# Optimization experiments

Measured on AMD Instinct MI355X. Metric: run time of the kernel, lower is better.

## Reference

```python
import math
import jax
import jax.numpy as jnp
from jax import lax

D_MODEL = 1024
BATCH = 8
SEQ = 4096
DEPTH = 4

GRID_W = 64
CTX_LEN = 256
N_EVEN = (DEPTH + 1) // 2
N_ODD = DEPTH // 2
HEAD_DIM = 64
A_WIDTH = D_MODEL // 2
A_HEADS = A_WIDTH // HEAD_DIM
DECAY_LORA = 64
ICLR_LORA = 64
GATE_LORA = 128
A_IN = 3 * A_WIDTH + 2 * DECAY_LORA + 2 * ICLR_LORA + GATE_LORA
RWKV_GN_EPS = 64e-5
B_WIDTH = D_MODEL - A_WIDTH
B_Q_HEADS = B_WIDTH // HEAD_DIM
B_KV_HEADS = 2
B_GROUP = B_Q_HEADS // B_KV_HEADS
B_IN = (B_Q_HEADS + 2 * B_KV_HEADS) * HEAD_DIM
EVEN_IN = A_IN + B_IN
WINDOW = 128
BLOCK = 128
ROPE_THETA = 10000.0
MASK_VALUE = -1e30
HY_ORDER = 2
HY_EMB = 33
HY_BANDS = (HY_EMB - 1) // 2
HY_FFN = 64
HY_TARGET = 1e-2
HY_FAST_PCT = 0.3
HY_SLOW_PCT = 1.5
HY_MOD_SHIFT = 0.05
FFN_HIDDEN = 2816
NORM_EPS = 1e-6


def rms_norm(x, g):
    xf = x.astype(jnp.float32)
    xf = xf * lax.rsqrt(jnp.mean(jnp.square(xf), axis=-1, keepdims=True) + NORM_EPS)
    return (xf * g).astype(x.dtype)


def modulate(h, shift, scale):
    return h * (1.0 + scale) + shift


def neighbours(z):
    zp = jnp.pad(z, ((0, 0), (1, 1), (0, 0)))
    return zp[:, :-2], zp[:, 2:]


def dwconv3(z, w, b):
    prev, nxt = neighbours(z)
    return prev * w[0] + z * w[1] + nxt * w[2] + b


def token_shift(z, mu_prev, mu_next):
    prev, nxt = neighbours(z)
    return z + mu_prev * (prev - z) + mu_next * (nxt - z)


def axial_rope(n_tokens):
    rows = n_tokens // GRID_W
    row = jnp.repeat(jnp.arange(rows), GRID_W).astype(jnp.float32)
    col = jnp.tile(jnp.arange(GRID_W), rows).astype(jnp.float32)
    n_freq = HEAD_DIM // 4
    inv = ROPE_THETA ** (-jnp.arange(n_freq, dtype=jnp.float32) / n_freq)
    ang = jnp.concatenate([row[:, None] * inv, col[:, None] * inv], axis=-1)
    return jnp.cos(ang), jnp.sin(ang)


def apply_rope(x, cos, sin):
    half = HEAD_DIM // 2
    x1, x2 = x[..., :half], x[..., half:]
    cos = cos[None, :, None, :].astype(x.dtype)
    sin = sin[None, :, None, :].astype(x.dtype)
    return jnp.concatenate([x1 * cos - x2 * sin, x1 * sin + x2 * cos], axis=-1)


def softmax_with_sink(s, sink):
    m = jnp.maximum(jnp.max(s, axis=-1, keepdims=True), sink)
    e = jnp.exp(s - m)
    return e / (jnp.sum(e, axis=-1, keepdims=True) + jnp.exp(sink - m))


def attn_heads(pb):
    bsz, n = pb.shape[:2]
    nq = B_Q_HEADS * HEAD_DIM
    nk = B_KV_HEADS * HEAD_DIM
    q = pb[..., :nq].reshape(bsz, n, B_Q_HEADS, HEAD_DIM)
    k = pb[..., nq:nq + nk].reshape(bsz, n, B_KV_HEADS, HEAD_DIM)
    v = pb[..., nq + nk:].reshape(bsz, n, B_KV_HEADS, HEAD_DIM)
    return q, k, v


def window_attention(q, k, v, kc, vc, sink):
    bsz, n = q.shape[:2]
    nb = n // BLOCK
    scale = HEAD_DIM ** -0.5
    qb = q.reshape(bsz, nb, BLOCK, B_KV_HEADS, B_GROUP, HEAD_DIM).transpose(1, 0, 2, 3, 4, 5)

    def band(t):
        tp = jnp.pad(t, ((0, 0), (BLOCK, BLOCK), (0, 0), (0, 0)))
        tp = tp.reshape(bsz, nb + 2, BLOCK, B_KV_HEADS, HEAD_DIM)
        tb = jnp.concatenate([tp[:, :-2], tp[:, 1:-1], tp[:, 2:]], axis=2)
        return tb.transpose(1, 0, 2, 3, 4)

    kb, vb = band(k), band(v)
    qi = jnp.arange(BLOCK)[:, None]
    kj = jnp.arange(3 * BLOCK)[None, :]
    in_window = jnp.abs(kj - BLOCK - qi) <= WINDOW
    sink_g = sink.reshape(B_KV_HEADS, B_GROUP)[None, :, :, None, None].astype(jnp.float32)

    def one_block(args):
        blk, q_blk, k_blk, v_blk = args
        kpos = blk * BLOCK - BLOCK + kj
        valid = in_window & (kpos >= 0) & (kpos < n)
        s_loc = jnp.einsum('bqhgd,bkhd->bhgqk', q_blk, k_blk).astype(jnp.float32) * scale
        s_loc = jnp.where(valid, s_loc, MASK_VALUE)
        s_ctx = jnp.einsum('bqhgd,bkhd->bhgqk', q_blk, kc).astype(jnp.float32) * scale
        p = softmax_with_sink(jnp.concatenate([s_loc, s_ctx], axis=-1), sink_g).astype(v.dtype)
        o = jnp.einsum('bhgqk,bkhd->bqhgd', p[..., :3 * BLOCK], v_blk)
        return o + jnp.einsum('bhgqk,bkhd->bqhgd', p[..., 3 * BLOCK:], vc)

    out = lax.map(one_block, (jnp.arange(nb), qb, kb, vb))
    return out.transpose(1, 0, 2, 3, 4, 5).reshape(bsz, n, B_Q_HEADS * HEAD_DIM)


def context_attention(qc, kc, vc, sink):
    bsz, n = qc.shape[:2]
    qg = qc.reshape(bsz, n, B_KV_HEADS, B_GROUP, HEAD_DIM)
    s = jnp.einsum('bqhgd,bkhd->bhgqk', qg, kc).astype(jnp.float32) * (HEAD_DIM ** -0.5)
    sink_g = sink.reshape(B_KV_HEADS, B_GROUP)[None, :, :, None, None].astype(jnp.float32)
    p = softmax_with_sink(s, sink_g).astype(vc.dtype)
    return jnp.einsum('bhgqk,bkhd->bqhgd', p, vc).reshape(bsz, n, B_Q_HEADS * HEAD_DIM)


def rwkv7_inputs(za, ep):
    bsz, n = za.shape[:2]
    C = A_WIDTH
    r = za[..., :C]
    k = za[..., C:2 * C]
    v = za[..., 2 * C:3 * C]
    o = 3 * C
    wd = za[..., o:o + 2 * DECAY_LORA].reshape(bsz, n, 2, DECAY_LORA)
    o += 2 * DECAY_LORA
    ad = za[..., o:o + 2 * ICLR_LORA].reshape(bsz, n, 2, ICLR_LORA)
    o += 2 * ICLR_LORA
    gd = za[..., o:o + GATE_LORA]
    w_log = -jax.nn.softplus(-(ep['w0'] + jnp.einsum('btdr,drc->btdc', jnp.tanh(wd), ep['w2']))) - 0.5
    decay = jnp.exp(-jnp.exp(w_log.astype(jnp.float32)))
    a = jax.nn.sigmoid(ep['a0'] + jnp.einsum('btdr,drc->btdc', ad, ep['a2']))
    g = jax.nn.sigmoid(gd) @ ep['g2']
    kk = (k * ep['k_k']).astype(jnp.float32).reshape(bsz, n, A_HEADS, HEAD_DIM)
    kk = kk / jnp.maximum(jnp.sqrt(jnp.sum(kk * kk, axis=-1, keepdims=True)), 1e-12)
    kk = kk.reshape(bsz, n, C)
    k_dir = k[:, :, None, :] * (1.0 + (a - 1.0) * ep['k_a'])
    return {'r': r, 'decay': decay, 'k': k_dir, 'v': v, 'kk': kk, 'a': a, 'g': g}


def dir_layout(t):
    t = jnp.stack([t[:, :, 0], jnp.flip(t[:, :, 1], axis=1)], axis=0)
    _, bsz, n, _ = t.shape
    return t.reshape(2, bsz, n, A_HEADS, HEAD_DIM).transpose(2, 0, 1, 3, 4).astype(jnp.float32)


def shared_layout(t):
    return dir_layout(jnp.stack([t, t], axis=2))


def rwkv7_run(state0, inp):
    def step(S, xs):
        r_t, w_t, k_t, v_t, kk_t, a_t = xs
        sa = -jnp.einsum('dbhij,dbhj->dbhi', S, kk_t)
        S = S * w_t[..., None, :] + sa[..., None] * (kk_t * a_t)[..., None, :] + v_t[..., None] * k_t[..., None, :]
        return S, jnp.einsum('dbhij,dbhj->dbhi', S, r_t)

    xs = (shared_layout(inp['r']), dir_layout(inp['decay']), dir_layout(inp['k']),
          shared_layout(inp['v']), shared_layout(inp['kk']), dir_layout(inp['a']))
    S, ys = lax.scan(step, state0, xs)
    ys = ys.transpose(1, 2, 0, 3, 4)
    return S, ys[0] + jnp.flip(ys[1], axis=1)


def rwkv7_output(y, inp, ep, dtype):
    bsz, n = y.shape[:2]
    mu = jnp.mean(y, axis=-1, keepdims=True)
    var = jnp.var(y, axis=-1, keepdims=True)
    yn = ((y - mu) * lax.rsqrt(var + RWKV_GN_EPS)).reshape(bsz, n, A_WIDTH) * ep['ln_w'] + ep['ln_b']
    r = inp['r'].reshape(bsz, n, A_HEADS, HEAD_DIM)
    kd = inp['k'].reshape(bsz, n, 2, A_HEADS, HEAD_DIM)
    v = inp['v'].reshape(bsz, n, A_HEADS, HEAD_DIM)
    bonus = jnp.einsum('bthn,btdhn,hn->bth', r, kd, ep['r_k'])[..., None] * v
    return ((yn + bonus.reshape(bsz, n, A_WIDTH)) * inp['g']).astype(dtype)


def even_mixer(h_lat, h_ctx, ep, rope_cos, rope_sin, need_ctx):
    p_lat = h_lat @ ep['w_in']
    p_ctx = h_ctx @ ep['w_in']
    in_ctx = rwkv7_inputs(token_shift(p_ctx[..., :A_IN], ep['mu_prev'], ep['mu_next']), ep)
    in_lat = rwkv7_inputs(token_shift(p_lat[..., :A_IN], ep['mu_prev'], ep['mu_next']), ep)
    state0 = jnp.zeros((2, h_lat.shape[0], A_HEADS, HEAD_DIM, HEAD_DIM), jnp.float32)
    s_ctx, y_ctx = rwkv7_run(state0, in_ctx)
    _, y_lat = rwkv7_run(s_ctx, in_lat)
    a_lat = rwkv7_output(y_lat, in_lat, ep, h_lat.dtype)
    q_l, k_l, v_l = attn_heads(p_lat[..., A_IN:])
    q_c, k_c, v_c = attn_heads(p_ctx[..., A_IN:])
    q_l = apply_rope(rms_norm(q_l, ep['q_norm']), rope_cos, rope_sin)
    k_l = apply_rope(rms_norm(k_l, ep['k_norm']), rope_cos, rope_sin)
    k_c = rms_norm(k_c, ep['k_norm'])
    b_lat = window_attention(q_l, k_l, v_l, k_c, v_c, ep['sink'])
    out_lat = jnp.concatenate([a_lat, b_lat], axis=-1) @ ep['w_out']
    if not need_ctx:
        return out_lat, None
    a_ctx = rwkv7_output(y_ctx, in_ctx, ep, h_ctx.dtype)
    b_ctx = context_attention(rms_norm(q_c, ep['q_norm']), k_c, v_c, ep['sink'])
    out_ctx = jnp.concatenate([a_ctx, b_ctx], axis=-1) @ ep['w_out']
    return out_lat, out_ctx


def hyena_filter_spectra(n, op):
    t = jnp.linspace(0.0, 1.0, n, dtype=jnp.float32)[:, None]
    ang = 2.0 * math.pi * jnp.arange(n, dtype=jnp.float32)[:, None] / n
    f = jnp.linspace(1e-4, HY_BANDS - 1, HY_BANDS, dtype=jnp.float32)[None, :]
    z = jnp.concatenate([t, jnp.cos(f * ang), -jnp.sin(f * ang)], axis=-1)
    hdn = jnp.sin(op['f_freq'] * (z @ op['f_w1'] + op['f_b1']))
    hdn = jnp.sin(op['f_freq'] * (hdn @ op['f_w2'] + op['f_b2']))
    hdn = jnp.sin(op['f_freq'] * (hdn @ op['f_w3'] + op['f_b3']))
    h = (hdn @ op['f_out']).astype(jnp.float32).reshape(n, HY_ORDER, 2, D_MODEL)
    deltas = jnp.abs(jnp.linspace(math.log(HY_TARGET) / HY_SLOW_PCT, math.log(HY_TARGET) / HY_FAST_PCT,
                                  D_MODEL, dtype=jnp.float32))
    h = h * (jnp.exp(-t * deltas) + HY_MOD_SHIFT)[:, None, None, :]
    h_fwd, h_bwd = h[:, :, 0], h[:, :, 1]
    kern = jnp.concatenate([h_fwd[:1] + h_bwd[:1], h_fwd[1:],
                            jnp.zeros((1, HY_ORDER, D_MODEL), jnp.float32), jnp.flip(h_bwd[1:], axis=0)], axis=0)
    return jnp.fft.rfft(kern, axis=0)


def long_conv(u, kern_f, skip):
    n = u.shape[1]
    uf = jnp.fft.rfft(u.astype(jnp.float32), n=2 * n, axis=1)
    y = jnp.fft.irfft(uf * kern_f[None], n=2 * n, axis=1)[:, :n]
    return (y + u * skip).astype(u.dtype)
# ... rest of the reference not shown
```

## Files before the change

### kernel.hip

```cpp
#include <hip/hip_runtime.h>
#include <hip/hip_cooperative_groups.h>
#include <cstdio>
namespace cg = cooperative_groups;

typedef unsigned short bf16_t;
typedef short bf16x8 __attribute__((ext_vector_type(8)));
typedef float f32x4 __attribute__((ext_vector_type(4)));
typedef __bf16 bf16v2 __attribute__((ext_vector_type(2)));
#define DI __device__ __forceinline__
#ifndef PROBE_MASK
#define PROBE_MASK 0
#endif

constexpr int DM = 1024, NB = 8, SEQ = 4096, CTXL = 256, TPB = SEQ + CTXL, MROWS = NB * TPB;
constexpr int A_IN = 1920, EVEN_IN = 2688, PW = 2688, LW = 384, LOW = 2560, FF = 2816, FF2 = 5632, HY3 = 3072;
constexpr int NTHR = 512;
constexpr int TP = 264;
constexpr int LDS_BYTES = 256 * TP * 2;

enum { I_X = 0, I_C, I_CTX, I_CCTX, I_ADAW, I_ADAB, I_N1G, I_N2G, I_FUP, I_FCW, I_FCB, I_FDN,
       I_EWIN, I_EMUP, I_EMUN, I_EW0, I_EW2, I_EA0, I_EA2, I_EG2, I_EKK, I_EKA, I_ERK, I_ELNW, I_ELNB, I_EQN, I_EKN, I_ESINK, I_EWOUT,
       I_OWIN, I_OBIN, I_OCW, I_OCB, I_OFW1, I_OFB1, I_OFW2, I_OFB2, I_OFW3, I_OFB3, I_OFREQ, I_OFOUT, I_OSKIP, I_OWOUT, I_OBOUT, N_IN };

struct Params { const float* in[N_IN]; float* out; char* ws; };
struct DevP { const float* const* in; float* out; char* ws; bool dry; };

constexpr size_t OFF_XC = 0;
constexpr size_t OFF_MOD = OFF_XC + (size_t)NB * CTXL * DM * 4;
constexpr size_t OFF_HDNL = OFF_MOD + (size_t)4 * 9 * 6144 * 4;
constexpr size_t OFF_HDNC = OFF_HDNL + (size_t)2 * 4096 * 64 * 4;
constexpr size_t OFF_TW = OFF_HDNC + (size_t)2 * 256 * 64 * 4;
constexpr size_t OFF_ROPE = OFF_TW + (size_t)4096 * 8;
constexpr size_t OFF_KN = OFF_ROPE + (size_t)4096 * 32 * 8;
constexpr size_t OFF_WT = OFF_KN + (size_t)MROWS * 8 * 4;
constexpr size_t WT_WIN = 0, WT_LORA = 3145728, WT_WOUT = WT_LORA + 983040, WT_WUP = WT_WOUT + 1048576, WT_WDN = WT_WUP + 5767168, WT_END = WT_WDN + 2883584;
constexpr size_t OFF_H = OFF_WT + WT_END * 2;
constexpr size_t OFF_BIG = OFF_H + (size_t)MROWS * DM * 2;
constexpr size_t OFF_LO = OFF_BIG + (size_t)NB * HY3 * TPB * 2;
constexpr size_t WS_END = OFF_LO + (size_t)MROWS * LOW * 2;
constexpr size_t OFF_BAR = WS_END;
constexpr size_t OFF_WT2 = OFF_BAR + 16384;
constexpr size_t WS_END2 = OFF_WT2 + WT_END * 2;
constexpr size_t OFF_L = OFF_BIG + (size_t)MROWS * PW * 2;

DI float bf2f(bf16_t h) { return __uint_as_float(((unsigned)h) << 16); }
DI unsigned pack2(float a, float b) { bf16v2 v = {(__bf16)a, (__bf16)b}; return __builtin_bit_cast(unsigned, v); }
DI bf16_t f2bf(float a) { __bf16 v = (__bf16)a; return __builtin_bit_cast(bf16_t, v); }
DI float lo16(unsigned u) { return __uint_as_float(u << 16); }
DI float hi16(unsigned u) { return __uint_as_float(u & 0xffff0000u); }
DI float sigmoidf_(float x) { return 1.f / (1.f + __expf(-x)); }
DI float siluf_(float x) { return x / (1.f + __expf(-x)); }
DI float dpp_sum16(float x) {
  x += __builtin_bit_cast(float, __builtin_amdgcn_update_dpp(0, __builtin_bit_cast(int, x), 0x128, 0xf, 0xf, false));
  x += __builtin_bit_cast(float, __builtin_amdgcn_update_dpp(0, __builtin_bit_cast(int, x), 0x124, 0xf, 0xf, false));
  x += __builtin_bit_cast(float, __builtin_amdgcn_update_dpp(0, __builtin_bit_cast(int, x), 0x122, 0xf, 0xf, false));
  x += __builtin_bit_cast(float, __builtin_amdgcn_update_dpp(0, __builtin_bit_cast(int, x), 0x121, 0xf, 0xf, false));
  return x;
}
DI float bperm_xor(float v, int lane, int mask) {
  return __builtin_bit_cast(float, __builtin_amdgcn_ds_bpermute((lane ^ mask) << 2, __builtin_bit_cast(int, v)));
}
DI float sum16(float v) { return dpp_sum16(v); }
DI float wave_sum(float v, int lane) { v = dpp_sum16(v); v += bperm_xor(v, lane, 16); v += bperm_xor(v, lane, 32); return v; }
DI float* xrow(const DevP& p, int row, int& mi) {
  int b = row / TPB, s = row - b * TPB;
  if (s < CTXL) { mi = 8; return (float*)(p.ws + OFF_XC) + ((size_t)(b * CTXL + s)) * DM; }
  mi = b; return p.out + ((size_t)(b * SEQ + s - CTXL)) * DM;
}
DI bool prev_valid(int row) { int s = row % TPB; return s != 0 && s != CTXL; }
DI bool next_valid(int row) { int s = row % TPB; return s != CTXL - 1 && s != TPB - 1; }

constexpr int HT = 128 * 64;
DI const char* uni_ptr(const char* q) {
  unsigned lo = __builtin_amdgcn_readfirstlane((unsigned)(unsigned long long)q), hi = __builtin_amdgcn_readfirstlane((unsigned)((unsigned long long)q >> 32));
  return (const char*)(const __attribute__((address_space(1))) char*)(((unsigned long long)hi << 32) | lo);
}
DI const float* pin(const DevP& p, int i) { return (const float*)uni_ptr((const char*)p.in[i]); }
DI int lds_byte(int r, int c) { int st = (r >> 4) * 2 + (c >> 5), rr = r & 15, cc = c & 31, ob = rr * 64 + cc * 2; return st * 1024 + (ob ^ (((ob >> 9) & 1) << 5)); }
DI void stage_rc(int b, int& R, int& C) { int st = b / 1024, sb = b % 1024, swz = sb ^ (((sb >> 9) & 1) << 5); R = (st >> 1) * 16 + swz / 64; C = (st & 1) * 32 + (swz % 64) / 2; }

#define WAIT_V(n) asm volatile("s_waitcnt vmcnt(" #n ")" ::: "memory")
#define WAIT_L(n) asm volatile("s_waitcnt lgkmcnt(" #n ")" ::: "memory")
#define BAR __builtin_amdgcn_s_barrier()
#define SCHED __builtin_amdgcn_sched_barrier(0)

enum { M_RES = 0, M_LORA = 1, M_FFN = 2, M_EVEN = 3, M_ODD = 4 };

struct GemmCall {
  const bf16_t* A; int lda; int M; int ksk; int ksoff;
  const bf16_t* Bt; int K;
  const float* bias; const float* mod; int msel;
  const float* e0; const float* e1; const float* e2; const float* e3;
  bf16_t* o0; bf16_t* o1;
  int mode;
};

template <int MODE>
DI void gemm_tile(const DevP& p, bf16_t* shm, const GemmCall& g, int pm, int pn, const int tid_, const int bid_) {
  constexpr bool CONV = (MODE >= M_FFN);
  constexpr int S = (MODE == M_ODD) ? 248 : 254, HALO = (MODE == M_ODD) ? 4 : 1;
  const int tid = tid_;
  const int K = g.K;
  int arow0, brow0, brow1;
  if (CONV) arow0 = pm * S - HALO; else arow0 = pm * 256;
  if (MODE == M_FFN) { brow0 = pn * 128; brow1 = FF + pn * 128; } else { brow0 = pn * 256; brow1 = pn * 256 + 128; }
  unsigned aoffv, boffv;
  { int r, c; stage_rc(tid * 16, r, c); aoffv = (unsigned)(r * g.lda + c) * 2u; boffv = (unsigned)(r * K + c) * 2u; }
  const long abase0 = (long)arow0 * g.lda, bbase0 = (long)brow0 * K, bbase1 = (long)brow1 * K;
  const bf16_t* gA = g.A; const bf16_t* gB = g.Bt; const int ksk = g.ksk, ksoff = g.ksoff;
  const int wvu = __builtin_amdgcn_readfirstlane(tid >> 6);
#define SA(b, h) (shm + ((b) * 2 + (h)) * HT)
#define SB(b, h) (shm + (4 + (b) * 2 + (h)) * HT)
#define STAGE_A(P, h, kt) do { const int _k = (kt); \
    const char* _b0 = uni_ptr((const char*)(gA + abase0 + (long)(h) * 128 * g.lda + _k * 64 + (_k >= ksk ? ksoff : 0))); \
    const char* _b1 = uni_ptr(_b0 + (long)128 * g.lda); \
    unsigned _o0 = aoffv; asm volatile("" : "+v"(_o0)); \
    __builtin_amdgcn_global_load_lds((const unsigned*)(_b0 + (size_t)_o0), (unsigned*)((char*)(P) + wvu * 1024), 16, 0, 0); \
    __builtin_amdgcn_global_load_lds((const unsigned*)(_b1 + (size_t)_o0), (unsigned*)((char*)(P) + wvu * 1024 + 8192), 16, 0, 0); } while (0)
#define STAGE_B(P, h, kt) do { \
    const char* _b0 = uni_ptr((const char*)(gB + ((h) ? bbase1 : bbase0) + (kt) * 64)); \
    const char* _b1 = uni_ptr(_b0 + (long)128 * K); \
    unsigned _o0 = boffv; asm volatile("" : "+v"(_o0)); \
    __builtin_amdgcn_global_load_lds((const unsigned*)(_b0 + (size_t)_o0), (unsigned*)((char*)(P) + wvu * 1024), 16, 0, 0); \
    __builtin_amdgcn_global_load_lds((const unsigned*)(_b1 + (size_t)_o0), (unsigned*)((char*)(P) + wvu * 1024 + 8192), 16, 0, 0); } while (0)
#define LDA(dst, b, h) for (int m = 0; m < 4; ++m) for (int k = 0; k < 2; ++k) \
    dst[m][k] = *reinterpret_cast<const bf16x8*>((char*)SA(b, h) + lds_byte(wr * 64 + m * 16 + fr, k * 32 + fq * 8))
#define LDB(dst, b, h) for (int n = 0; n < 2; ++n) for (int k = 0; k < 2; ++k) \
    dst[n][k] = *reinterpret_cast<const bf16x8*>((char*)SB(b, h) + lds_byte(wc * 32 + n * 16 + fr, k * 32 + fq * 8))
#define MMA(ai, bj, At, Bx) do { __builtin_amdgcn_s_setprio(1); \
    for (int m = 0; m < 4; ++m) for (int n = 0; n < 2; ++n) for (int k = 0; k < 2; ++k) \
// ... 8 lines not shown
  STAGE_B(SB(0, 1), 1, 0); STAGE_A(SA(0, 1), 1, 0);
  if (wr == 1) BAR;
  WAIT_V(4); BAR;
  STAGE_B(SB(1, 0), 0, 1); STAGE_A(SA(1, 0), 0, 1); STAGE_B(SB(1, 1), 1, 1);
  WAIT_V(6); BAR;
  for (int t = 0; t < nt; t += 2) {
    const int t1 = t + 1, t2 = (t + 2 < nt) ? t + 2 : nt - 1, t3 = (t + 3 < nt) ? t + 3 : nt - 1;
    LDB(B0, 0, 0); SCHED; LDA(At, 0, 0); STAGE_A(SA(1, 1), 1, t1);
    WAIT_L(8); BAR; WAIT_L(0); MMA(0, 0, At, B0); BAR; SCHED;
    LDB(B1, 0, 1); STAGE_B(SB(0, 0), 0, t2);
    BAR; WAIT_L(0); MMA(0, 1, At, B1); BAR;
    LDA(At, 0, 1); STAGE_A(SA(0, 0), 0, t2);
    BAR; WAIT_L(0); MMA(1, 0, At, B0); BAR; SCHED;
    STAGE_B(SB(0, 1), 1, t2);
    WAIT_V(6); BAR; MMA(1, 1, At, B1); BAR;
    LDB(B0, 1, 0); SCHED; LDA(At, 1, 0); STAGE_A(SA(0, 1), 1, t2);
    WAIT_L(8); BAR; WAIT_L(0); MMA(0, 0, At, B0); BAR; SCHED;
    LDB(B1, 1, 1); STAGE_B(SB(1, 0), 0, t3);
    BAR; WAIT_L(0); MMA(0, 1, At, B1); BAR;
    LDA(At, 1, 1); STAGE_A(SA(1, 0), 0, t3);
    BAR; WAIT_L(0); MMA(1, 0, At, B0); BAR; SCHED;
    STAGE_B(SB(1, 1), 1, t3);
    WAIT_V(6); BAR; MMA(1, 1, At, B1); BAR;
  }
  WAIT_V(0);
  if (wr == 0) BAR;
#undef SA
#undef SB
#undef STAGE_A
#undef STAGE_B
#undef LDA
#undef LDB
#undef MMA
  if (PROBE_MASK != 0 && p.dry && MODE != M_RES) { __syncthreads(); return; }
  int te = tid; asm volatile("" : "+v"(te));
  const int ewr = te >> 8, ewc = (te >> 6) & 3, efr = te & 15, efq = (te & 63) >> 4;
  if (MODE == M_RES) {
    int mi; (void)xrow(p, pm * 256, mi);
    const float* gate = g.mod + mi * 6144 + g.msel * 1024;
    f32x4 gv[4], bb[4];
#pragma unroll
    for (int k = 0; k < 4; ++k) {
      const int col = pn * 256 + (k >> 1) * 128 + ewc * 32 + (k & 1) * 16 + efq * 4;
      gv[k] = *(const f32x4*)(gate + col);
      bb[k] = g.bias ? *(const f32x4*)(g.bias + col) : (f32x4){0.f, 0.f, 0.f, 0.f};
    }
#pragma unroll
    for (int ai = 0; ai < 2; ++ai)
#pragma unroll
      for (int mh = 0; mh < 4; mh += 2) {
        f32x4 xv[2][4]; float* xps[2];
#pragma unroll
        for (int m = 0; m < 2; ++m) {
          int mi2; xps[m] = xrow(p, pm * 256 + ai * 128 + ewr * 64 + (mh + m) * 16 + efr, mi2);
#pragma unroll
          for (int k = 0; k < 4; ++k) xv[m][k] = *(const f32x4*)(xps[m] + pn * 256 + (k >> 1) * 128 + ewc * 32 + (k & 1) * 16 + efq * 4);
        }
#pragma unroll
        for (int m = 0; m < 2; ++m)
#pragma unroll
          for (int k = 0; k < 4; ++k) {
            const f32x4 x = xv[m][k] + gv[k] * (acc[ai][k >> 1][mh + m][k & 1] + bb[k]);
            if (!p.dry) *(f32x4*)(xps[m] + pn * 256 + (k >> 1) * 128 + ewc * 32 + (k & 1) * 16 + efq * 4) = x;
          }
      }
    __syncthreads();
  } else if (MODE == M_LORA) {
    f32x4 cvs[4];
#pragma unroll
    for (int k = 0; k < 4; ++k) { const int col = pn * 256 + (k >> 1) * 128 + ewc * 32 + (k & 1) * 16 + efq * 4;
      cvs[k] = (f32x4){0.f, 0.f, 0.f, 0.f};
      if (col < 1024) cvs[k] = *(const f32x4*)(g.e0 + col); else if (col < 2048) cvs[k] = *(const f32x4*)(g.e1 + col - 1024); }
#pragma unroll
    for (int bj = 0; bj < 2; ++bj)
#pragma unroll
      for (int n = 0; n < 2; ++n) {
        const int col = pn * 256 + bj * 128 + ewc * 32 + n * 16 + efq * 4;
        const f32x4 cv = cvs[bj * 2 + n];
#pragma unroll
        for (int ai = 0; ai < 2; ++ai)
#pragma unroll
          for (int m = 0; m < 4; ++m) {
            const int row = pm * 256 + ai * 128 + ewr * 64 + m * 16 + efr;
            f32x4 a = acc[ai][bj][m][n];
            float o[4];
#pragma unroll
            for (int j = 0; j < 4; ++j) {
              float v = a[j] + cv[j];
              if (col < 1024) o[j] = 0.6065306597126334f * __builtin_amdgcn_rcpf(1.f + __expf(-v));
              else if (col < 2048) o[j] = __builtin_amdgcn_rcpf(1.f + __expf(-v));
              else o[j] = v;
            }
            uint2 pk = {pack2(o[0], o[1]), pack2(o[2], o[3])};
            *(uint2*)(g.o0 + (size_t)row * LOW + col) = pk;
          }
      }
    __syncthreads();
  } else {
    __syncthreads();
    bf16_t* T = shm;
#pragma unroll
    for (int bj = 0; bj < 2; ++bj)
#pragma unroll
      for (int n = 0; n < 2; ++n) {
        const int col = bj * 128 + ewc * 32 + n * 16 + efq * 4;
        f32x4 bv = {0.f, 0.f, 0.f, 0.f};
        if (MODE == M_ODD) bv = *(const f32x4*)(g.bias + pn * 256 + col);
#pragma unroll
        for (int ai = 0; ai < 2; ++ai)
// ... 67 lines not shown
            else if (col >= 1792 && col < 1920) z = sigmoidf_(z);
            o[e] = z;
          }
          uint4 pk = {pack2(o[0], o[1]), pack2(o[2], o[3]), pack2(o[4], o[5]), pack2(o[6], o[7])};
          if (col >= 1536 && col < 1920) *(uint4*)(g.o1 + (size_t)grow * LW + (col - 1536)) = pk;
          else *(uint4*)(g.o0 + (size_t)grow * PW + col) = pk;
        }
      }
    } else {
      const int rgs = te & 3, csub = te >> 2;
#pragma unroll 1
      for (int cp = 0; cp < 2; ++cp) {
        const int cl = cp * 128 + csub, col = pn * 256 + cl;
        const float w0 = g.e0[col], w1 = g.e0[HY3 + col], w2 = g.e0[2 * HY3 + col], cb = g.e1[col];
#pragma unroll 1
        for (int rg = rgs; rg < 31; rg += 4) {
          const int grow0 = pm * S + rg * 8;
          if (grow0 >= g.M) break;
          const int i0 = HALO + rg * 8;
          float tv[10];
#pragma unroll
          for (int q = 0; q < 10; ++q) tv[q] = bf2f(T[(i0 - 1 + q) * TP + cl]);
          const int b = grow0 / TPB, s0 = grow0 - b * TPB;
          if (s0 == 0 || s0 == CTXL) tv[0] = 0.f;
          if (s0 + 8 == CTXL || s0 + 8 == TPB) tv[9] = 0.f;
          float o[8];
#pragma unroll
          for (int q = 0; q < 8; ++q) o[q] = w0 * tv[q] + (w1 * tv[q + 1] + (w2 * tv[q + 2] + cb));
          uint4 pk = {pack2(o[0], o[1]), pack2(o[2], o[3]), pack2(o[4], o[5]), pack2(o[6], o[7])};
          *(uint4*)(g.o0 + ((size_t)(b * HY3 + col)) * TPB + s0) = pk;
        }
      }
    }
    __syncthreads();
  }
}

template <int MODE>
DI void gemm_phase(const DevP& p, bf16_t* shm, const GemmCall& g, int nM, int nN, const int tid_, const int bid_) {
  const int total = nM * nN, share = (total + 7) >> 3, xcd = bid_ & 7, lb = bid_ >> 3, nlb = (int)gridDim.x >> 3;
  const int lend = min((xcd + 1) * share, total), nig = 8 * nN;
  for (int L = xcd * share + lb; L < lend; L += nlb) {
    const int gid = L / nig, fm = gid * 8, gsz = min(nM - fm, 8), wi = L - gid * nig;
    gemm_tile<MODE>(p, shm, g, fm + wi % gsz, wi / gsz, tid_, bid_);
  }
}

DI void wconv(const float* src, int K, int N, bf16_t* dst, float* sh, const int tid_, const int bid_, const int nwk_) {
  const int tid = tid_, tk = K / 64, tn = N / 64, ntile = tk * tn;
  const int kk0 = tid >> 4, nn4 = (tid & 15) * 4;
  int it = bid_;
  f32x4 v0 = {0.f, 0.f, 0.f, 0.f}, v1 = v0;
  if (it < ntile) { const int k0 = (it / tn) * 64, n0 = (it % tn) * 64;
    v0 = *(const f32x4*)(src + (size_t)(k0 + kk0) * N + n0 + nn4); v1 = *(const f32x4*)(src + (size_t)(k0 + kk0 + 32) * N + n0 + nn4); }
  while (it < ntile) {
    const int k0 = (it / tn) * 64, n0 = (it % tn) * 64;
    sh[kk0 * 65 + nn4] = v0[0]; sh[kk0 * 65 + nn4 + 1] = v0[1]; sh[kk0 * 65 + nn4 + 2] = v0[2]; sh[kk0 * 65 + nn4 + 3] = v0[3];
    sh[(kk0 + 32) * 65 + nn4] = v1[0]; sh[(kk0 + 32) * 65 + nn4 + 1] = v1[1]; sh[(kk0 + 32) * 65 + nn4 + 2] = v1[2]; sh[(kk0 + 32) * 65 + nn4 + 3] = v1[3];
    __syncthreads();
    const int itn = it + nwk_;
    if (itn < ntile) { const int k1 = (itn / tn) * 64, n1 = (itn % tn) * 64;
      v0 = *(const f32x4*)(src + (size_t)(k1 + kk0) * N + n1 + nn4); v1 = *(const f32x4*)(src + (size_t)(k1 + kk0 + 32) * N + n1 + nn4); }
    { const int nn = tid >> 3, kp = (tid & 7) * 8;
      uint4 pk = {pack2(sh[kp * 65 + nn], sh[(kp + 1) * 65 + nn]), pack2(sh[(kp + 2) * 65 + nn], sh[(kp + 3) * 65 + nn]),
                  pack2(sh[(kp + 4) * 65 + nn], sh[(kp + 5) * 65 + nn]), pack2(sh[(kp + 6) * 65 + nn], sh[(kp + 7) * 65 + nn])};
      *(uint4*)(dst + (size_t)(n0 + nn) * K + k0 + kp) = pk; }
    __syncthreads();
    it = itn;
  }
}

DI void norm_phase(const DevP& p, int layer, int which, const int tid_, const int bid_) {
  const float* gw = pin(p, which ? I_N2G : I_N1G) + layer * DM;
  const float* mod = (const float*)(p.ws + OFF_MOD) + (size_t)layer * 9 * 6144;
  bf16_t* H = (bf16_t*)(p.ws + OFF_H);
  const int lane = tid_ & 63, gw_id = bid_ * 8 + (tid_ >> 6), nw = gridDim.x * 8;
  for (int row0 = gw_id; row0 < MROWS; row0 += 2 * nw) {
    const int row1 = row0 + nw; const bool has1 = row1 < MROWS;
    int mi0, mi1; const float* xp0 = xrow(p, row0, mi0); const float* xp1 = xrow(p, has1 ? row1 : row0, mi1);
    f32x4 v0[4], v1[4]; float ss0 = 0.f, ss1 = 0.f;
#pragma unroll
    for (int q = 0; q < 4; ++q) { v0[q] = *(const f32x4*)(xp0 + q * 256 + lane * 4); v1[q] = *(const f32x4*)(xp1 + q * 256 + lane * 4); }
#pragma unroll
    for (int q = 0; q < 4; ++q) { ss0 += v0[q][0] * v0[q][0] + v0[q][1] * v0[q][1] + v0[q][2] * v0[q][2] + v0[q][3] * v0[q][3];
                                  ss1 += v1[q][0] * v1[q][0] + v1[q][1] * v1[q][1] + v1[q][2] * v1[q][2] + v1[q][3] * v1[q][3]; }
    ss0 = wave_sum(ss0, lane); ss1 = wave_sum(ss1, lane);
    const float rstd0 = rsqrtf(ss0 * (1.f / DM) + 1e-6f), rstd1 = rsqrtf(ss1 * (1.f / DM) + 1e-6f);
    const float* sh0 = mod + mi0 * 6144 + (which ? 3 : 0) * 1024; const float* sh1 = mod + mi1 * 6144 + (which ? 3 : 0) * 1024;
#pragma unroll
    for (int q = 0; q < 4; ++q) {
      const int c = q * 256 + lane * 4;
      const f32x4 gg = *(const f32x4*)(gw + c);
      { const f32x4 s1 = *(const f32x4*)(sh0 + 1024 + c), s0 = *(const f32x4*)(sh0 + c); float o[4];
#pragma unroll
        for (int j = 0; j < 4; ++j) o[j] = v0[q][j] * rstd0 * gg[j] * (1.f + s1[j]) + s0[j];
        uint2 pk = {pack2(o[0], o[1]), pack2(o[2], o[3])};
        *(uint2*)(H + (size_t)row0 * DM + c) = pk; }
      if (has1) { const f32x4 s1 = *(const f32x4*)(sh1 + 1024 + c), s0 = *(const f32x4*)(sh1 + c); float o[4];
#pragma unroll
        for (int j = 0; j < 4; ++j) o[j] = v1[q][j] * rstd1 * gg[j] * (1.f + s1[j]) + s0[j];
        uint2 pk = {pack2(o[0], o[1]), pack2(o[2], o[3])};
        *(uint2*)(H + (size_t)row1 * DM + c) = pk; }
    }
  }
}

DI void phase_setup(const DevP& p, char* shmc, const int tid_, const int bid_) {
  const int tid = tid_;
  const size_t gtid = (size_t)bid_ * NTHR + tid, gn = (size_t)gridDim.x * NTHR;
  { const f32x4* s = (const f32x4*)pin(p, I_X); f32x4* d = (f32x4*)p.out; const size_t n = (size_t)NB * SEQ * DM / 4;
    { size_t i = gtid;
      for (; i + 3 * gn < n; i += 4 * gn) { const f32x4 a0 = s[i], a1 = s[i + gn], a2 = s[i + 2 * gn], a3 = s[i + 3 * gn]; d[i] = a0; d[i + gn] = a1; d[i + 2 * gn] = a2; d[i + 3 * gn] = a3; }
      for (; i < n; i += gn) d[i] = s[i]; }
    const f32x4* s2 = (const f32x4*)pin(p, I_CTX); f32x4* d2 = (f32x4*)(p.ws + OFF_XC); const size_t n2 = (size_t)NB * CTXL * DM / 4;
    for (size_t i = gtid; i < n2; i += gn) d2[i] = s2[i]; }
  { float2* tw = (float2*)(p.ws + OFF_TW);
    for (size_t i = gtid; i < 4096; i += gn) { float sn, cs; sincospif((float)i / 4096.f, &sn, &cs); tw[i] = make_float2(cs, -sn); }
    float2* rp = (float2*)(p.ws + OFF_ROPE);
    for (size_t i = gtid; i < 4096 * 32; i += gn) { int t = (int)(i >> 5), f = (int)(i & 31); float pos = (f < 16) ? (float)(t / 64) : (float)(t % 64);
      float inv = powf(10000.f, -(float)(f & 15) / 16.f); float a = pos * inv; rp[i] = make_float2(cosf(a), sinf(a)); } }
  { float* sc = (float*)shmc;
    float* red = sc + 9 * 1024;
    for (int i = tid; i < 9 * 1024; i += NTHR) { int mi = i >> 10, k = i & 1023; float v = (mi < 8) ? pin(p, I_C)[mi * 1024 + k] : pin(p, I_CCTX)[k]; sc[i] = siluf_(v); }
    __syncthreads();
    float* mod = (float*)(p.ws + OFF_MOD);
    float* red2 = sc + 9 * 1024;
    for (int it = bid_; it < 4 * 48; it += gridDim.x) {
      const int l = it / 48, c0 = (it % 48) * 128, n4 = (tid & 31) * 4, ks = tid >> 5;
      const float* w = pin(p, I_ADAW) + (size_t)l * 1024 * 6144 + c0 + n4;
      f32x4 a[9];
#pragma unroll
      for (int q = 0; q < 9; ++q) a[q] = (f32x4){0.f, 0.f, 0.f, 0.f};
#pragma unroll 8
      for (int k = ks * 64; k < ks * 64 + 64; ++k) { const f32x4 wv = *(const f32x4*)(w + (size_t)k * 6144);
#pragma unroll
        for (int q = 0; q < 9; ++q) a[q] += sc[q * 1024 + k] * wv; }
#pragma unroll
      for (int q = 0; q < 9; ++q) *(f32x4*)(red2 + (ks * 9 + q) * 128 + n4) = a[q];
      __syncthreads();
      for (int o = tid; o < 9 * 128; o += NTHR) { const int q = o >> 7, c = o & 127; float sum = 0.f;
#pragma unroll
        for (int k2 = 0; k2 < 16; ++k2) sum += red2[(k2 * 9 + q) * 128 + c];
        mod[((size_t)l * 9 + q) * 6144 + c0 + c] = sum + pin(p, I_ADAB)[l * 6144 + c0 + c]; }
      __syncthreads();
    }
  }
  { float* scr = (float*)shmc + (tid >> 6) * 128;
    const int lane = tid & 63, gw_id = bid_ * 8 + (tid >> 6), nw = gridDim.x * 8;
    for (int r = gw_id; r < 2 * (4096 + 256); r += nw) {
      const int j = r / 4352, rr = r % 4352, type = rr >= 4096, i = type ? rr - 4096 : rr, n = type ? 256 : 4096;
      const float tpos = (float)i / (float)(n - 1), ang = 6.283185307179586f * (float)i / (float)n;
      float z = 0.f;
      if (lane == 0) z = tpos;
      else if (lane <= 32) { int e = (lane - 1) & 15; float f = 1e-4f + (float)e * ((15.f - 1e-4f) / 15.f); z = (lane <= 16) ? cosf(f * ang) : -sinf(f * ang); }
      scr[lane] = z;
      __builtin_amdgcn_wave_barrier();
      const float fr = pin(p, I_OFREQ)[j * 64 + lane];
      float a = pin(p, I_OFB1)[j * 64 + lane];
      { const float* W = pin(p, I_OFW1) + (size_t)j * 33 * 64 + lane; float wr_[33];
#pragma unroll
        for (int e = 0; e < 33; ++e) wr_[e] = W[e * 64];
        __builtin_amdgcn_sched_barrier(0);
#pragma unroll
        for (int e = 0; e < 33; ++e) a += scr[e] * wr_[e]; }
      float h = sinf(fr * a);
      scr[64 + lane] = h;
      __builtin_amdgcn_wave_barrier();
      a = pin(p, I_OFB2)[j * 64 + lane];
// ... 159 lines not shown
      float* yb = ybuf + (c & 1) * TT * 32;
      f32x4 Lq[3], Lka[3], Lkd[3], Lw[3], Lr[3]; float Lv[3]; float2 Lc[3];
#define SCAN_LD(slot, st) do { const float* q_ = sb + (st) * STEPF; \
        Lq[slot] = *(const f32x4*)(q_ + 4 * l16); Lka[slot] = *(const f32x4*)(q_ + 64 + 4 * l16); Lkd[slot] = *(const f32x4*)(q_ + 128 + 4 * l16); \
        Lw[slot] = *(const f32x4*)(q_ + 192 + 4 * l16); Lr[slot] = *(const f32x4*)(q_ + 256 + 4 * l16); Lv[slot] = q_[320 + rloc]; Lc[slot] = *(const float2*)(q_ + 352); } while (0)
      SCAN_LD(0, 0); SCAN_LD(1, 1);
      float yp[16];
#pragma unroll
      for (int st = 0; st < TT; ++st) {
        if (st + 2 < TT) SCAN_LD((st + 2) % 3, st + 2);
        __builtin_amdgcn_sched_barrier(0);
        { const int sl_ = st % 3;
          const f32x4 qq = Lq[sl_], kka = Lka[sl_], kd = Lkd[sl_], w = Lw[sl_], r = Lr[sl_]; const float v = Lv[sl_]; const float2 cc = Lc[sl_];
          float pd = S[0] * qq[0] + S[1] * qq[1] + S[2] * qq[2] + S[3] * qq[3];
          pd = dpp_sum16(pd);
#pragma unroll
          for (int e = 0; e < 4; ++e) S[e] = S[e] * w[e] + sa * kka[e] + v * kd[e];
          sa = -pd - sa * cc.x - v * cc.y;
          yp[st & 15] = S[0] * r[0] + S[1] * r[1] + S[2] * r[2] + S[3] * r[3];
        }
        if ((st & 15) == 15) {
          const bool h8 = l16 & 8, h4 = l16 & 4, h2 = l16 & 2, h1 = l16 & 1;
#pragma unroll
          for (int k = 0; k < 8; ++k) { const float a = yp[k], bq = yp[k + 8]; yp[k] = (h8 ? bq : a) + dppf<0x128>(h8 ? a : bq); }
#pragma unroll
          for (int k = 0; k < 4; ++k) { const float a = yp[k], bq = yp[k + 4]; yp[k] = (h4 ? bq : a) + dppf<0x141>(h4 ? a : bq); }
#pragma unroll
          for (int k = 0; k < 2; ++k) { const float a = yp[k], bq = yp[k + 2]; yp[k] = (h2 ? bq : a) + dppf<0x4E>(h2 ? a : bq); }
          { const float a = yp[0], bq = yp[1]; yp[0] = (h1 ? bq : a) + dppf<0xB1>(h1 ? a : bq); }
          yb[((st - 15) + l16) * 32 + rloc] = yp[0];
        }
      }
#undef SCAN_LD
      if (c + 1 < NCH) lstore((c + 1) & 1);
      __syncthreads();
      {
        const int sl = tid >> 4, i2 = (tid & 15) * 2;
        const int row = rowof(c * TT + sl);
        *(unsigned*)(Y + ((size_t)d * MROWS + row) * 512 + h * 64 + half * 32 + i2) = pack2(yb[sl * 32 + i2], yb[sl * 32 + i2 + 1]);
      }
    }
    __syncthreads();
  }
}

DI void phase_attn(const DevP& p, int j, char* shmc, const int tid_, const int bid_) {
  bf16_t* P = (bf16_t*)(p.ws + OFF_BIG);
  constexpr int KP = 72;
  bf16_t* Ks = (bf16_t*)shmc;
  bf16_t* Vs = Ks + 2 * 64 * KP;
  const int tid = tid_, wid = tid >> 6, lane = tid & 63, fr = lane & 15, fq = lane >> 4;
  const int gh = wid & 3, th = wid >> 2;
  const float C2 = 0.125f * 1.4426950408889634f;
  for (int it = bid_; it < 544; it += gridDim.x) {
    int b, kvh, qb0, isctx;
    if (it < 512) { b = it >> 6; kvh = (it >> 5) & 1; qb0 = it & 31; isctx = 0; }
    else { int i2 = it - 512; b = i2 >> 2; kvh = (i2 >> 1) & 1; qb0 = i2 & 1; isctx = 1; }
    const int head = kvh * 4 + gh;
    const int tq0 = qb0 * 128 + th * 64;
    const int rowbase = b * TPB + (isctx ? 0 : CTXL);
    bf16x8 bq[4][2];
#pragma unroll
    for (int qb = 0; qb < 4; ++qb)
#pragma unroll
      for (int ds = 0; ds < 2; ++ds)
        bq[qb][ds] = *(const bf16x8*)(P + (size_t)(rowbase + tq0 + qb * 16 + fr) * PW + A_IN + head * 64 + ds * 32 + fq * 8);
    f32x4 O[4][4];
#pragma unroll
    for (int a = 0; a < 4; ++a)
#pragma unroll
      for (int c = 0; c < 4; ++c) O[a][c] = (f32x4){0.f, 0.f, 0.f, 0.f};
    const float sinkl = pin(p, I_ESINK)[j * 8 + head] * 1.4426950408889634f;
    float mrun[4], lrun[4];
#pragma unroll
    for (int qb = 0; qb < 4; ++qb) { mrun[qb] = sinkl; lrun[qb] = (fq == 0) ? 1.f : 0.f; }
    const int ntile = isctx ? 4 : 10;
    auto tile_row0 = [&](int ti, bool& valid, bool& lat) -> int {
      if (!isctx && ti < 6) { int kb = qb0 * 128 + (ti - 2) * 64; lat = true; valid = (kb >= 0 && kb < SEQ); return b * TPB + CTXL + kb; }
      int ci = isctx ? ti : ti - 6; lat = false; valid = true; return b * TPB + ci * 64;
    };
    uint4 kreg, vreg;
    const int lkey = tid >> 3, ldg = tid & 7;
    auto gl = [&](int ti) { bool v, l; int r0 = tile_row0(ti, v, l); if (v) {
        const bf16_t* src = P + (size_t)(r0 + lkey) * PW + A_IN + 512 + kvh * 64 + ldg * 8;
        kreg = *(const uint4*)src; vreg = *(const uint4*)(src + 128); } };
    auto ls = [&](int ti, int bi) { bool v, l; tile_row0(ti, v, l); if (v) {
        *(uint4*)(Ks + bi * 64 * KP + lkey * KP + ldg * 8) = kreg;
        bf16_t* vt = Vs + bi * 64 * KP; const unsigned* vr = (const unsigned*)&vreg;
#pragma unroll
        for (int e = 0; e < 8; ++e) vt[(ldg * 8 + e) * KP + lkey] = (bf16_t)((e & 1) ? (vr[e >> 1] >> 16) : (vr[e >> 1] & 0xffffu)); } };
    __syncthreads();
    gl(0); ls(0, 0);
    __syncthreads();
    for (int ti = 0; ti < ntile; ++ti) {
      if (ti + 1 < ntile) gl(ti + 1);
      bool valid, lat; const int r0 = tile_row0(ti, valid, lat);
      bool work = valid;
      const int kt0 = lat ? (r0 - (b * TPB + CTXL)) : 0;
      if (lat && (kt0 + 63 < tq0 - 128 || kt0 > tq0 + 63 + 128)) work = false;
      if (work) {
        const bf16_t* kt = Ks + (ti & 1) * 64 * KP; const bf16_t* vt = Vs + (ti & 1) * 64 * KP;
        f32x4 Sx[4][4];
#pragma unroll
        for (int kb = 0; kb < 4; ++kb) {
          bf16x8 ak0 = *(const bf16x8*)(kt + (kb * 16 + fr) * KP + fq * 8), ak1 = *(const bf16x8*)(kt + (kb * 16 + fr) * KP + 32 + fq * 8);
#pragma unroll
          for (int qb = 0; qb < 4; ++qb) {
// ... 411 lines not shown
  }
  nloc = mine > 0u ? mine : 1u; nx = cnt > 0u ? cnt : 1u;
}
DI void xcd_barrier(const XcdBarrier& b, int tid) {
  asm volatile("s_waitcnt vmcnt(0)" ::: "memory");
  __syncthreads();
  if (tid == 0) {
    unsigned* bar = b.bar;
    __builtin_amdgcn_s_waitcnt(0);
    unsigned nloc = b.st[0], nx = b.st[1];
    if (nloc == 0u) { xcd_barrier_complete(bar, b.x, nloc, nx); b.st[0] = nloc; b.st[1] = nx; }
    const unsigned old = xb_add(&bar[XB_XSUB(b.x)], 1u);
    const unsigned gen = old / nloc;
    if (old + 1u == (gen + 1u) * nloc) {
      __builtin_amdgcn_fence(__ATOMIC_RELEASE, "agent");
      asm volatile("s_waitcnt vmcnt(0)" ::: "memory");
      const unsigned og = xb_add(&bar[XB_TOP], 1u);
      const unsigned tg = og / nx;
      if (og + 1u == (tg + 1u) * nx) xb_add(&bar[XB_TOPGEN], 1u);
      else XB_SPIN(xb_ld(&bar[XB_TOPGEN]) == tg, bar);
      __builtin_amdgcn_fence(__ATOMIC_ACQUIRE, "agent");
      xb_add(&bar[XB_XGEN(b.x)], 1u);
      asm volatile("s_waitcnt vmcnt(0)" ::: "memory");
    } else {
      XB_SPIN(xb_ld(&bar[XB_XGEN(b.x)]) == gen, bar);
      __builtin_amdgcn_fence(__ATOMIC_ACQUIRE, "agent");
      asm volatile("s_waitcnt vmcnt(0)" ::: "memory");
    }
  }
  __syncthreads();
}

constexpr int NPHASE = 1 + 4 * 9;
#define NREP(t) (((PROBE_MASK >> (t)) & 1) ? 2 : 1)
#define REP(t, nonidem, call) for (int r_ = 0; r_ < NREP(t); ++r_) { p.dry = (nonidem) && (r_ + 1 < NREP(t)); call; }

template <int EN>
__global__ void __launch_bounds__(NTHR) fwd_kernel(Params pk, int ph0, int ph1, int coop) {
  extern __shared__ __attribute__((aligned(16))) char shm[];
  __shared__ const float* in_tab[N_IN];
  if (threadIdx.x < N_IN) in_tab[threadIdx.x] = pk.in[threadIdx.x];
  __shared__ uint4 xb_words;
  if (threadIdx.x == 0) xb_words = make_uint4(0u, 0u, 0u, 0u);
  __syncthreads();
  XcdBarrier xb; xb.bar = (unsigned*)(pk.ws + OFF_BAR); xb.x = xb_xcc_id(); xb.st = (volatile LAS unsigned*)&xb_words;
  if (EN == 0xffff && coop && threadIdx.x == 0) (void)xb_add(&xb.bar[XB_XCNT(xb.x)], 1u);
  bf16_t* shb = (bf16_t*)shm;
  const int wave_s = __builtin_amdgcn_readfirstlane(threadIdx.x >> 6);
  const int phend = (EN == 0xffff) ? ph1 : ph0 + 1;
  for (int ph = ph0; ph < phend; ++ph) {
    int lane_; asm volatile("v_mbcnt_lo_u32_b32 %0, -1, 0\n\tv_mbcnt_hi_u32_b32 %0, -1, %0" : "=v"(lane_));
    int tid_ = wave_s * 64 + lane_, bid_ = blockIdx.x;
    asm volatile("" : "+s"(bid_));
    DevP p; p.in = in_tab; p.dry = false;
    { unsigned long long w = (unsigned long long)pk.ws, o = (unsigned long long)pk.out;
      unsigned wl = (unsigned)w, wh = (unsigned)(w >> 32), ol = (unsigned)o, oh = (unsigned)(o >> 32);
      asm volatile("" : "+s"(wl), "+s"(wh), "+s"(ol), "+s"(oh));
      p.ws = (char*)(__attribute__((address_space(1))) char*)(((unsigned long long)wh << 32) | wl);
      p.out = (float*)(__attribute__((address_space(1))) float*)(((unsigned long long)oh << 32) | ol); }
    int conv_next = -1, conv_parts = 0;
    GemmCall g{}; int nM = 0, nN = 0; bool do_gemm = false, skip_sync = false;
    if (ph == 0) { if constexpr (EN & 1) REP(0, false, phase_setup(p, shm, tid_, bid_)) }
    else {
      const int layer = (ph - 1) / 9, sub = (ph - 1) % 9, even = (layer & 1) == 0, j = layer >> 1;
      const float* mod = (const float*)(p.ws + OFF_MOD) + (size_t)layer * 9 * 6144;
      const bf16_t* wt = (const bf16_t*)(p.ws + ((layer & 1) ? OFF_WT2 : OFF_WT));
      g.M = MROWS; g.ksk = 1 << 30; g.ksoff = 0;
      if (sub == 0) { if constexpr (EN & 2) REP(1, false, phase_start(p, layer, shm, tid_, bid_)) }
      else if (sub == 1) {
        g.A = (const bf16_t*)(p.ws + OFF_H); g.lda = DM; g.Bt = wt + WT_WIN; g.K = DM; do_gemm = true;
        if (even) { g.e0 = pin(p, I_EMUP) + j * A_IN; g.e1 = pin(p, I_EMUN) + j * A_IN; g.o0 = (bf16_t*)(p.ws + OFF_BIG); g.o1 = (bf16_t*)(p.ws + OFF_L);
          g.mode = M_EVEN; nM = (MROWS + 253) / 254; nN = 11; }
        else { g.bias = pin(p, I_OBIN) + j * HY3; g.e0 = pin(p, I_OCW) + (size_t)j * 3 * HY3; g.e1 = pin(p, I_OCB) + j * HY3; g.o0 = (bf16_t*)(p.ws + OFF_BIG);
          g.mode = M_ODD; nM = (MROWS + 247) / 248; nN = 12; }
      } else if (sub == 2) {
        if (even) {
          g.A = (const bf16_t*)(p.ws + OFF_L); g.lda = LW; g.Bt = wt + WT_LORA; g.K = LW;
          g.e0 = pin(p, I_EW0) + j * 1024; g.e1 = pin(p, I_EA0) + j * 1024; g.o0 = (bf16_t*)(p.ws + OFF_LO);
          g.mode = M_LORA; nM = MROWS / 256; nN = LOW / 256; do_gemm = true;
          if constexpr (EN & 32) phase_qkprep(p, j, tid_, bid_);
        } else { if constexpr (EN & 64) REP(6, true, phase_hyena(p, j, shm, tid_, bid_)) }
      } else if (sub == 3) {
        if (even) { if constexpr (EN & 128) REP(7, false, phase_scan(p, j, shm, tid_, bid_)) if constexpr (EN & 256) REP(8, true, phase_attn(p, j, shm, tid_, bid_))
          if (layer < 3) { __syncthreads();
            if ((int)gridDim.x == 256) { if (bid_ >= 32) convert_layer(p, layer + 1, (bf16_t*)(p.ws + (((layer + 1) & 1) ? OFF_WT2 : OFF_WT)), shm, tid_, bid_ - 32, 224, 4); }
            else convert_layer(p, layer + 1, (bf16_t*)(p.ws + (((layer + 1) & 1) ? OFF_WT2 : OFF_WT)), shm, tid_, bid_, (int)gridDim.x, 4); } }
        else { if constexpr (EN & 512) REP(9, false, phase_transpose(p, shm, tid_, bid_)) }
      } else if (sub == 4) {
        if (even) { if constexpr (EN & 1024) phase_rwkv_out(p, j, tid_, bid_); }
        else skip_sync = true;
      } else if (sub == 5) {
        g.Bt = wt + WT_WOUT; g.K = DM; g.mod = mod; g.msel = 2; g.mode = M_RES; nM = MROWS / 256; nN = DM / 256; do_gemm = true;
        if (layer < 3) { conv_next = layer + 1; conv_parts = 1; }
        if (even) { g.A = (const bf16_t*)(p.ws + OFF_BIG); g.lda = PW; g.ksk = 8; g.ksoff = A_IN - 512; g.bias = nullptr; }
        else { g.A = (const bf16_t*)(p.ws + OFF_H); g.lda = DM; g.bias = pin(p, I_OBOUT) + j * DM; }
      } else if (sub == 6) { if constexpr (EN & 4096) REP(12, false, norm_phase(p, layer, 1, tid_, bid_)) }
      else if (sub == 7) {
        g.A = (const bf16_t*)(p.ws + OFF_H); g.lda = DM; g.Bt = wt + WT_WUP; g.K = DM;
        g.e0 = pin(p, I_FCW) + (size_t)layer * 3 * FF2; g.e1 = pin(p, I_FCB) + (size_t)layer * FF2; g.o0 = (bf16_t*)(p.ws + OFF_BIG);
        g.mode = M_FFN; nM = (MROWS + 253) / 254; nN = FF / 128; do_gemm = true;
      } else {
        g.A = (const bf16_t*)(p.ws + OFF_BIG); g.lda = FF; g.Bt = wt + WT_WDN; g.K = FF; g.mod = mod; g.msel = 5; g.bias = nullptr;
        if (layer < 3) { conv_next = layer + 1; conv_parts = ((layer + 1) & 1) ? 2 : 4; }
        g.mode = M_RES; nM = MROWS / 256; nN = DM / 256; do_gemm = true;
      }
    }
    if (do_gemm) {
// ... 56 lines not shown
```

Before: 8.677 ms.

## Read inputs directly in first phases instead of copying x/ctx in setup

Result: no change. 8.668 ms (-0.1%).

```diff
diff --git a/kernel.hip b/kernel.hip
--- a/kernel.hip
+++ b/kernel.hip
@@ -23,7 +23,7 @@
        I_OWIN, I_OBIN, I_OCW, I_OCB, I_OFW1, I_OFB1, I_OFW2, I_OFB2, I_OFW3, I_OFB3, I_OFREQ, I_OFOUT, I_OSKIP, I_OWOUT, I_OBOUT, N_IN };
 
 struct Params { const float* in[N_IN]; float* out; char* ws; };
-struct DevP { const float* const* in; float* out; char* ws; bool dry; };
+struct DevP { const float* const* in; float* out; char* ws; bool dry; bool xin; };
 
 constexpr size_t OFF_XC = 0;
 constexpr size_t OFF_MOD = OFF_XC + (size_t)NB * CTXL * DM * 4;
@@ -43,6 +43,7 @@
 constexpr size_t WS_END2 = OFF_WT2 + WT_END * 2;
 constexpr size_t OFF_L = OFF_BIG + (size_t)MROWS * PW * 2;
 
+DI f32x4 ld_nt16(const float* q) { return __builtin_nontemporal_load((const f32x4*)q); }
 DI float bf2f(bf16_t h) { return __uint_as_float(((unsigned)h) << 16); }
 DI unsigned pack2(float a, float b) { bf16v2 v = {(__bf16)a, (__bf16)b}; return __builtin_bit_cast(unsigned, v); }
 DI bf16_t f2bf(float a) { __bf16 v = (__bf16)a; return __builtin_bit_cast(bf16_t, v); }
@@ -76,6 +77,12 @@
   return (const char*)(const __attribute__((address_space(1))) char*)(((unsigned long long)hi << 32) | lo);
 }
 DI const float* pin(const DevP& p, int i) { return (const float*)uni_ptr((const char*)p.in[i]); }
+DI const float* xrow_src(const DevP& p, int row, int& mi) {
+  if (!p.xin) return xrow(p, row, mi);
+  const int b = row / TPB, s = row - b * TPB;
+  if (s < CTXL) { mi = 8; return pin(p, I_CTX) + ((size_t)(b * CTXL + s)) * DM; }
+  mi = b; return pin(p, I_X) + ((size_t)(b * SEQ + s - CTXL)) * DM;
+}
 DI int lds_byte(int r, int c) { int st = (r >> 4) * 2 + (c >> 5), rr = r & 15, cc = c & 31, ob = rr * 64 + cc * 2; return st * 1024 + (ob ^ (((ob >> 9) & 1) << 5)); }
 DI void stage_rc(int b, int& R, int& C) { int st = b / 1024, sb = b % 1024, swz = sb ^ (((sb >> 9) & 1) << 5); R = (st >> 1) * 16 + swz / 64; C = (st & 1) * 32 + (swz % 64) / 2; }
 
@@ -190,9 +197,11 @@
         f32x4 xv[2][4]; float* xps[2];
 #pragma unroll
         for (int m = 0; m < 2; ++m) {
-          int mi2; xps[m] = xrow(p, pm * 256 + ai * 128 + ewr * 64 + (mh + m) * 16 + efr, mi2);
-#pragma unroll
-          for (int k = 0; k < 4; ++k) xv[m][k] = *(const f32x4*)(xps[m] + pn * 256 + (k >> 1) * 128 + ewc * 32 + (k & 1) * 16 + efq * 4);
+          int mi2; const int rw = pm * 256 + ai * 128 + ewr * 64 + (mh + m) * 16 + efr;
+          xps[m] = xrow(p, rw, mi2);
+          const float* xs = p.xin ? xrow_src(p, rw, mi2) : xps[m];
+#pragma unroll
+          for (int k = 0; k < 4; ++k) xv[m][k] = *(const f32x4*)(xs + pn * 256 + (k >> 1) * 128 + ewc * 32 + (k & 1) * 16 + efq * 4);
         }
 #pragma unroll
         for (int m = 0; m < 2; ++m)
@@ -366,7 +375,7 @@
   int it = bid_;
   f32x4 v0 = {0.f, 0.f, 0.f, 0.f}, v1 = v0;
   if (it < ntile) { const int k0 = (it / tn) * 64, n0 = (it % tn) * 64;
-    v0 = *(const f32x4*)(src + (size_t)(k0 + kk0) * N + n0 + nn4); v1 = *(const f32x4*)(src + (size_t)(k0 + kk0 + 32) * N + n0 + nn4); }
+    v0 = ld_nt16(src + (size_t)(k0 + kk0) * N + n0 + nn4); v1 = ld_nt16(src + (size_t)(k0 + kk0 + 32) * N + n0 + nn4); }
   while (it < ntile) {
     const int k0 = (it / tn) * 64, n0 = (it % tn) * 64;
     sh[kk0 * 65 + nn4] = v0[0]; sh[kk0 * 65 + nn4 + 1] = v0[1]; sh[kk0 * 65 + nn4 + 2] = v0[2]; sh[kk0 * 65 + nn4 + 3] = v0[3];
@@ -374,7 +383,7 @@
     __syncthreads();
     const int itn = it + nwk_;
     if (itn < ntile) { const int k1 = (itn / tn) * 64, n1 = (itn % tn) * 64;
-      v0 = *(const f32x4*)(src + (size_t)(k1 + kk0) * N + n1 + nn4); v1 = *(const f32x4*)(src + (size_t)(k1 + kk0 + 32) * N + n1 + nn4); }
+      v0 = ld_nt16(src + (size_t)(k1 + kk0) * N + n1 + nn4); v1 = ld_nt16(src + (size_t)(k1 + kk0 + 32) * N + n1 + nn4); }
     { const int nn = tid >> 3, kp = (tid & 7) * 8;
       uint4 pk = {pack2(sh[kp * 65 + nn], sh[(kp + 1) * 65 + nn]), pack2(sh[(kp + 2) * 65 + nn], sh[(kp + 3) * 65 + nn]),
                   pack2(sh[(kp + 4) * 65 + nn], sh[(kp + 5) * 65 + nn]), pack2(sh[(kp + 6) * 65 + nn], sh[(kp + 7) * 65 + nn])};
@@ -391,7 +400,7 @@
   const int lane = tid_ & 63, gw_id = bid_ * 8 + (tid_ >> 6), nw = gridDim.x * 8;
   for (int row0 = gw_id; row0 < MROWS; row0 += 2 * nw) {
     const int row1 = row0 + nw; const bool has1 = row1 < MROWS;
-    int mi0, mi1; const float* xp0 = xrow(p, row0, mi0); const float* xp1 = xrow(p, has1 ? row1 : row0, mi1);
+    int mi0, mi1; const float* xp0 = xrow_src(p, row0, mi0); const float* xp1 = xrow_src(p, has1 ? row1 : row0, mi1);
     f32x4 v0[4], v1[4]; float ss0 = 0.f, ss1 = 0.f;
 #pragma unroll
     for (int q = 0; q < 4; ++q) { v0[q] = *(const f32x4*)(xp0 + q * 256 + lane * 4); v1[q] = *(const f32x4*)(xp1 + q * 256 + lane * 4); }
@@ -422,12 +431,6 @@
 DI void phase_setup(const DevP& p, char* shmc, const int tid_, const int bid_) {
   const int tid = tid_;
   const size_t gtid = (size_t)bid_ * NTHR + tid, gn = (size_t)gridDim.x * NTHR;
-  { const f32x4* s = (const f32x4*)pin(p, I_X); f32x4* d = (f32x4*)p.out; const size_t n = (size_t)NB * SEQ * DM / 4;
-    { size_t i = gtid;
-      for (; i + 3 * gn < n; i += 4 * gn) { const f32x4 a0 = s[i], a1 = s[i + gn], a2 = s[i + 2 * gn], a3 = s[i + 3 * gn]; d[i] = a0; d[i + gn] = a1; d[i + 2 * gn] = a2; d[i + 3 * gn] = a3; }
-      for (; i < n; i += gn) d[i] = s[i]; }
-    const f32x4* s2 = (const f32x4*)pin(p, I_CTX); f32x4* d2 = (f32x4*)(p.ws + OFF_XC); const size_t n2 = (size_t)NB * CTXL * DM / 4;
-    for (size_t i = gtid; i < n2; i += gn) d2[i] = s2[i]; }
   { float2* tw = (float2*)(p.ws + OFF_TW);
     for (size_t i = gtid; i < 4096; i += gn) { float sn, cs; sincospif((float)i / 4096.f, &sn, &cs); tw[i] = make_float2(cs, -sn); }
     float2* rp = (float2*)(p.ws + OFF_ROPE);
@@ -693,7 +696,8 @@
   const int tid = tid_, wid = tid >> 6, lane = tid & 63, fr = lane & 15, fq = lane >> 4;
   const int gh = wid & 3, th = wid >> 2;
   const float C2 = 0.125f * 1.4426950408889634f;
-  for (int it = bid_; it < 544; it += gridDim.x) {
+  for (int it0 = bid_; it0 < 544; it0 += gridDim.x) {
+    const int it = ((int)gridDim.x == 256 && it0 < 512) ? ((it0 & ~255) | ((it0 & 7) << 5) | ((it0 >> 3) & 31)) : it0;
     int b, kvh, qb0, isctx;
     if (it < 512) { b = it >> 6; kvh = (it >> 5) & 1; qb0 = it & 31; isctx = 0; }
     else { int i2 = it - 512; b = i2 >> 2; kvh = (i2 >> 1) & 1; qb0 = i2 & 1; isctx = 1; }
@@ -1211,7 +1215,7 @@
     int lane_; asm volatile("v_mbcnt_lo_u32_b32 %0, -1, 0\n\tv_mbcnt_hi_u32_b32 %0, -1, %0" : "=v"(lane_));
     int tid_ = wave_s * 64 + lane_, bid_ = blockIdx.x;
     asm volatile("" : "+s"(bid_));
-    DevP p; p.in = in_tab; p.dry = false;
+    DevP p; p.in = in_tab; p.dry = false; p.xin = (ph == 1 || ph == 6);
     { unsigned long long w = (unsigned long long)pk.ws, o = (unsigned long long)pk.out;
       unsigned wl = (unsigned)w, wh = (unsigned)(w >> 32), ol = (unsigned)o, oh = (unsigned)(o >> 32);
       asm volatile("" : "+s"(wl), "+s"(wh), "+s"(ol), "+s"(oh));
```
